# Kernel tuning notes

Measured on AMD Instinct MI355X. Metric: run time of the kernel, lower is better.

Reference implementation:

```python
import jax, jax.numpy as jnp
from jax import lax

D_MODEL = 1024
BATCH = 8
SEQ = 2048
DEPTH = 2

CTX_LEN = 256
GRID_W = 64
N_MOD = 9
D_FF = 2816
EPS = 1e-6
A_HEADS = 4
A_HEAD_DIM = 128
A_WIDTH = A_HEADS * A_HEAD_DIM
MLSTM_CHUNK = 128
CONV_W = 3
B_GROUPS = 4
B_GROUP_DIM = 128
B_WIDTH = B_GROUPS * B_GROUP_DIM
SGU_CHUNK = 128
EVEN_IN = 4 * A_WIDTH + 4 * A_HEADS + 2 * B_WIDTH
EVEN_MIX = A_WIDTH + B_WIDTH
C_HEADS = 16
C_KV_HEADS = 4
C_GROUP = C_HEADS // C_KV_HEADS
C_HEAD_DIM = 64
WINDOW = 128
ATTN_BLOCK = 128
ODD_QKV = (C_HEADS + 2 * C_KV_HEADS) * C_HEAD_DIM
ROPE_BASE = 10000.0
N_EVEN = (DEPTH + 1) // 2
N_ODD = DEPTH // 2


f32 = jnp.float32


def _rms_norm(t):
    tf = t.astype(f32)
    return (tf * lax.rsqrt(jnp.mean(tf * tf, axis=-1, keepdims=True) + EPS)).astype(t.dtype)


def _modulation(s, w, b):
    m = s @ w + b
    return m.reshape(s.shape[0], N_MOD, 1, D_MODEL)


def _modulate(h, shift, scale):
    return _rms_norm(h) * (1.0 + scale) + shift


def _swiglu(h, w_in, w_out):
    g, u = jnp.split(h @ w_in, 2, axis=-1)
    return (jax.nn.silu(g) * u) @ w_out


def _axial_rope_tables(T):
    rows = T // GRID_W
    row, col = jnp.meshgrid(jnp.arange(rows), jnp.arange(GRID_W), indexing='ij')
    n_freq = C_HEAD_DIM // 4
    inv = ROPE_BASE ** (-jnp.arange(n_freq, dtype=f32) / n_freq)
    ang = jnp.concatenate([row.reshape(-1, 1).astype(f32) * inv,
                           col.reshape(-1, 1).astype(f32) * inv], axis=-1)
    return jnp.cos(ang), jnp.sin(ang)


def _apply_rope(t, cos, sin):
    x1, x2 = t[..., 0::2], t[..., 1::2]
    cs = cos[None, :, None, :].astype(t.dtype)
    sn = sin[None, :, None, :].astype(t.dtype)
    return jnp.stack([x1 * cs - x2 * sn, x1 * sn + x2 * cs], axis=-1).reshape(t.shape)


def _centred_depthwise_conv(x, w):
    C = x.shape[-1]
    return lax.conv_general_dilated(x, w[:, None, :].astype(x.dtype), window_strides=(1,),
                                    padding=[(CONV_W // 2, CONV_W // 2)],
                                    dimension_numbers=('NWC', 'WIO', 'NWC'),
                                    feature_group_count=C)


def _zero_state(B_):
    return (jnp.zeros((B_, A_HEADS, A_HEAD_DIM, A_HEAD_DIM), f32),
            jnp.zeros((B_, A_HEADS, A_HEAD_DIM), f32),
            jnp.zeros((B_, A_HEADS), f32))


def _mlstm_chunkwise(q, k, v, ig, lf, state):
    B_, H, T, d = q.shape
    L = MLSTM_CHUNK
    N = T // L
    q = q.reshape(B_, H, N, L, d)
    k = k.reshape(B_, H, N, L, d)
    v = v.reshape(B_, H, N, L, d)
    ig = ig.reshape(B_, H, N, L)
    b = jnp.cumsum(lf.reshape(B_, H, N, L), axis=-1)
    g = b[..., -1]
    a = g[..., None] - b + ig
    m_loc = jnp.max(a, axis=-1)
    w = jnp.exp(a - m_loc[..., None])
    C_loc = jnp.einsum('bhnl,bhnld,bhnle->bhnde', w, k, v)
    n_loc = jnp.einsum('bhnl,bhnld->bhnd', w, k)

    def step(carry, xs):
        C, n, m = carry
        g_j, m_loc_j, C_loc_j, n_loc_j = xs
        m_new = jnp.maximum(g_j + m, m_loc_j)
        dec = jnp.exp(g_j + m - m_new)
        add = jnp.exp(m_loc_j - m_new)
        C_new = dec[..., None, None] * C + add[..., None, None] * C_loc_j
        n_new = dec[..., None] * n + add[..., None] * n_loc_j
        return (C_new, n_new, m_new), (C, n, m)

    xs = (jnp.moveaxis(g, 2, 0), jnp.moveaxis(m_loc, 2, 0),
          jnp.moveaxis(C_loc, 2, 0), jnp.moveaxis(n_loc, 2, 0))
    final, (C_prev, n_prev, m_prev) = lax.scan(step, state, xs)
    C_prev = jnp.moveaxis(C_prev, 0, 2)
    n_prev = jnp.moveaxis(n_prev, 0, 2)
    m_prev = jnp.moveaxis(m_prev, 0, 2)

    e = b + m_prev[..., None]
    tril = jnp.tril(jnp.ones((L, L), dtype=bool))
    Dm = jnp.where(tril, b[..., :, None] - b[..., None, :] + ig[..., None, :], -jnp.inf)
    m_t = jnp.maximum(e, jnp.max(Dm, axis=-1))
    S = jnp.einsum('bhntd,bhnsd->bhnts', q, k) * jnp.exp(Dm - m_t[..., None])
    inter = jnp.exp(e - m_t)
    num = (jnp.einsum('bhnts,bhnse->bhnte', S, v)
           + inter[..., None] * jnp.einsum('bhntd,bhnde->bhnte', q, C_prev))
    den = jnp.sum(S, axis=-1) + inter * jnp.einsum('bhntd,bhnd->bhnt', q, n_prev)
    h = num / jnp.maximum(jnp.abs(den), jnp.exp(-m_t))[..., None]
    return h.reshape(B_, H, T, d), final


def _flip(ts):
    return tuple(jnp.flip(t, axis=2) for t in ts)


def _even_stream_inputs(n, w_in, conv_w, gate_b):
    B_, T, _ = n.shape
    p = n @ w_in
    qk, v, o, gates, uv = jnp.split(
        p, [2 * A_WIDTH, 3 * A_WIDTH, 4 * A_WIDTH, 4 * A_WIDTH + 4 * A_HEADS], axis=-1)
    q, k = jnp.split(jax.nn.silu(_centred_depthwise_conv(qk, conv_w)), 2, axis=-1)

    def heads(t):
        return t.reshape(B_, T, A_HEADS, A_HEAD_DIM).transpose(0, 2, 1, 3).astype(f32)

    q, k, v = heads(q), heads(k) * (A_HEAD_DIM ** -0.5), heads(v)
    gt = (gates.astype(f32) + gate_b.reshape(-1).astype(f32)).reshape(B_, T, 4, A_HEADS).transpose(2, 0, 3, 1)
    fwd = (gt[0], jax.nn.log_sigmoid(gt[1]))
    bwd = (gt[2], jax.nn.log_sigmoid(gt[3]))
    return (q, k, v), fwd, bwd, o, uv


def _spatial_gating(uv, norm_g, ws, sb):
    u, v = jnp.split(jax.nn.gelu(uv), 2, axis=-1)
    v = _rms_norm(v) * norm_g
    B_, T, _ = v.shape
    vb = v.reshape(B_, T // SGU_CHUNK, SGU_CHUNK, B_GROUPS, B_GROUP_DIM)
    mixed = jnp.einsum('gpq,bnqgc->bnpgc', ws, vb) + sb.T[:, :, None]
    return u * mixed.reshape(B_, T, B_WIDTH)


def _even_output(hsum, o, uv, mnorm, sgu_g, ws, sb, w_out):
    B_, H, T, d = hsum.shape
    hn = hsum * lax.rsqrt(jnp.mean(hsum * hsum, axis=-1, keepdims=True) + EPS) * mnorm[None, :, None, :].astype(f32)
    h_a = jax.nn.sigmoid(o) * hn.transpose(0, 2, 1, 3).reshape(B_, T, A_WIDTH).astype(o.dtype)
    h_b = _spatial_gating(uv, sgu_g, ws, sb)
    return jnp.concatenate([h_a, h_b], axis=-1) @ w_out


def _even_mixer(nx, nc, w_in, w_out, conv_w, gate_b, mnorm, sgu_g, ws, sb, need_ctx):
    qkv_c, fw_c, bw_c, o_c, uv_c = _even_stream_inputs(nc, w_in, conv_w, gate_b)
    qkv_x, fw_x, bw_x, o_x, uv_x = _even_stream_inputs(nx, w_in, conv_w, gate_b)
    zero = _zero_state(nx.shape[0])
    hc_f, st_f = _mlstm_chunkwise(*qkv_c, *fw_c, zero)
    hc_b, st_b = _mlstm_chunkwise(*_flip(qkv_c), *_flip(bw_c), zero)
    hx_f, _ = _mlstm_chunkwise(*qkv_x, *fw_x, st_f)
    hx_b, _ = _mlstm_chunkwise(*_flip(qkv_x), *_flip(bw_x), st_b)
    yx = _even_output(hx_f + jnp.flip(hx_b, axis=2), o_x, uv_x, mnorm, sgu_g, ws, sb, w_out)
    yc = None
    if need_ctx:
        yc = _even_output(hc_f + jnp.flip(hc_b, axis=2), o_c, uv_c, mnorm, sgu_g, ws, sb, w_out)
    return yx, yc


def _softmax_with_sink(sink, *scores):
    ref = scores[0]
    s0 = jnp.broadcast_to(sink[None, :, :, None, None].astype(f32), ref.shape[:-1] + (1,))
    p = jax.nn.softmax(jnp.concatenate([s0] + [s.astype(f32) for s in scores], axis=-1), axis=-1)
    parts = []
    off = 1
    for s in scores:
        parts.append(p[..., off:off + s.shape[-1]])
        off += s.shape[-1]
    return parts


def _window_attention(q, k, v, kc, vc, sink):
    B_, T, _, _ = q.shape
    nb = T // ATTN_BLOCK
    scale = C_HEAD_DIM ** -0.5
    qb = (q * scale).reshape(B_, nb, ATTN_BLOCK, C_KV_HEADS, C_GROUP, C_HEAD_DIM).transpose(1, 0, 2, 3, 4, 5)
    pad = ((0, 0), (ATTN_BLOCK, ATTN_BLOCK), (0, 0), (0, 0))
    kp, vp = jnp.pad(k, pad), jnp.pad(v, pad)
    offs = jnp.arange(ATTN_BLOCK)
    band_offs = jnp.arange(3 * ATTN_BLOCK) - ATTN_BLOCK

    def block(args):
        qj, j = args
        start = j * ATTN_BLOCK
        kj = lax.dynamic_slice_in_dim(kp, start, 3 * ATTN_BLOCK, axis=1)
        vj = lax.dynamic_slice_in_dim(vp, start, 3 * ATTN_BLOCK, axis=1)
        qpos = start + offs
        kpos = start + band_offs
        valid = (jnp.abs(qpos[:, None] - kpos[None, :]) <= WINDOW) & (kpos[None, :] >= 0) & (kpos[None, :] < T)
        s_band = jnp.where(valid, jnp.einsum('bqhgd,bkhd->bhgqk', qj, kj).astype(f32), -jnp.inf)
        s_ctx = jnp.einsum('bqhgd,bkhd->bhgqk', qj, kc)
        p_ctx, p_band = _softmax_with_sink(sink, s_ctx, s_band)
        return (jnp.einsum('bhgqk,bkhd->bqhgd', p_ctx.astype(vc.dtype), vc)
                + jnp.einsum('bhgqk,bkhd->bqhgd', p_band.astype(vj.dtype), vj))

    out = lax.map(block, (qb, jnp.arange(nb)))
    return out.transpose(1, 0, 2, 3, 4, 5).reshape(B_, T, C_HEADS * C_HEAD_DIM)


def _context_attention(qc, kc, vc, sink):
    B_, Tc = qc.shape[:2]
    q = (qc * (C_HEAD_DIM ** -0.5)).reshape(B_, Tc, C_KV_HEADS, C_GROUP, C_HEAD_DIM)
    (p,) = _softmax_with_sink(sink, jnp.einsum('bqhgd,bkhd->bhgqk', q, kc))
    return jnp.einsum('bhgqk,bkhd->bqhgd', p.astype(vc.dtype), vc).reshape(B_, Tc, C_HEADS * C_HEAD_DIM)


def _odd_mixer(nx, nc, w_qkv, w_out, sink, cos, sin, need_ctx):
    B_, T, _ = nx.shape
    Tc = nc.shape[1]
    qdim = C_HEADS * C_HEAD_DIM
    kvdim = C_KV_HEADS * C_HEAD_DIM
    q, k, v = jnp.split(nx @ w_qkv, [qdim, qdim + kvdim], axis=-1)
    q = _apply_rope(q.reshape(B_, T, C_HEADS, C_HEAD_DIM), cos, sin)
    k = _apply_rope(k.reshape(B_, T, C_KV_HEADS, C_HEAD_DIM), cos, sin)
    v = v.reshape(B_, T, C_KV_HEADS, C_HEAD_DIM)
    kc, vc = jnp.split(nc @ w_qkv[:, qdim:], 2, axis=-1)
    kc = kc.reshape(B_, Tc, C_KV_HEADS, C_HEAD_DIM)
    vc = vc.reshape(B_, Tc, C_KV_HEADS, C_HEAD_DIM)
    sink = sink.reshape(C_KV_HEADS, C_GROUP)
    yx = _window_attention(q, k, v, kc, vc, sink) @ w_out
    yc = None
    if need_ctx:
        qc = (nc @ w_qkv[:, :qdim]).reshape(B_, Tc, C_HEADS, C_HEAD_DIM)
        yc = _context_attention(qc, kc, vc, sink) @ w_out
    return yx, yc


def setup_inputs(seed: int = 0) -> dict:
    key = jax.random.key(seed)
    ks = jax.random.split(key, 20)
    D = D_MODEL

    def nrm(k, shape, scale):
        return jax.random.normal(k, shape, jnp.float32) * scale
# ... rest of the reference not shown
```

## Files before the change

### kernel.hip

```cpp
#include <hip/hip_runtime.h>
#include <hip/hip_cooperative_groups.h>
#include <cstdio>
#include <cstdint>
namespace cg = cooperative_groups;
namespace pg8 {
#define PG8_LAS __attribute__((address_space(3)))
typedef unsigned short bf16_t;
typedef short bf16x8 __attribute__((ext_vector_type(8)));
typedef float f32x4 __attribute__((ext_vector_type(4)));
typedef unsigned u32x4 __attribute__((ext_vector_type(4)));
constexpr int BM = 256, BK = 64, HALF = 128, HTB = HALF * BK * 2  , STAGE_BYTES = 8 * HTB, NXCD = 8, WGM = 8;

__host__ __device__ __forceinline__ int lds_byte(int r, int c) { const int st = (r >> 4) * 2 + (c >> 5), rr = r & 15, cc = c & 31, ob = rr * 64 + cc * 2; return st * 1024 + (ob ^ (((ob >> 9) & 1) << 5)); }
__host__ __device__ __forceinline__ void stage_rc(int b, int& R, int& C) { const int st = b / 1024, sb = b % 1024, swz = sb ^ (((sb >> 9) & 1) << 5); R = (st >> 1) * 16 + swz / 64; C = (st & 1) * 32 + (swz % 64) / 2; }
__host__ __device__ __forceinline__ int perm32(int rho) { const int n = rho >> 4, i = rho & 15; return 8 * (i >> 2) + 4 * n + (i & 3); }

struct Unit { int pm, pn, k0, nt; };
struct Gemm { const bf16_t* A; const bf16_t* Bt; int M, N, K; };

struct StaticOrder {
    int nM, nN, nwg, G, c, ntf;
    __host__ __device__ void init(int M, int N, int G_, int c_, int K_) { nM = M / BM; nN = N / BM; nwg = nM * nN; G = G_; c = c_; ntf = K_ / BK; }
    __host__ __device__ __forceinline__ bool next(int i, Unit& u) const {
        const long L = (long)i * G + c; if (L >= nwg) return false;
// ... 374 lines not shown
    int tid_ = threadIdx.x; asm volatile("" : "+v"(tid_)); const int tid = tid_, lane = tid & 63, wid = __builtin_amdgcn_readfirstlane(tid >> 6), G = gridDim.x;
    unsigned char* ws = KA(ws);
    {
        LAS float* s = (LAS float*)lds;
        LAS float* red = (LAS float*)(lds + 36864);
        for (int i = tid; i < 9 * 1024; i += NTHREADS) { const float v = (i < 8192) ? KA(c)[i] : KA(c_ctx)[i - 8192]; s[i] = v / (1.f + expf(-v)); }
        __syncthreads();
        float* mod = (float*)(ws + WS_MOD);
        for (int tile = blockIdx.x; tile < 288; tile += G) {
            const int l = tile / 144, cg = tile % 144, n = cg * 64 + lane, kg = wid;
            float acc[9];
#pragma unroll
            for (int bi = 0; bi < 9; ++bi) acc[bi] = 0.f;
            const float* wp = KA(ada_w) + ((size_t)l * 1024 + kg * 128) * 9216 + n;
#pragma unroll 4
            for (int kk = 0; kk < 128; ++kk) {
                const float w = wp[(size_t)kk * 9216];
#pragma unroll
                for (int bi = 0; bi < 9; ++bi) acc[bi] += s[bi * 1024 + kg * 128 + kk] * w;
            }
#pragma unroll
            for (int bi = 0; bi < 9; ++bi) red[(kg * 9 + bi) * 64 + lane] = acc[bi];
            __syncthreads();
            for (int i = tid; i < 576; i += NTHREADS) {
                const int bi = i >> 6, cc = i & 63; float sum = 0.f;
#pragma unroll
                for (int k2 = 0; k2 < 8; ++k2) sum += red[(k2 * 9 + bi) * 64 + cc];
                mod[((size_t)l * 9 + bi) * 9216 + cg * 64 + cc] = sum + KA(ada_b)[l * 9216 + cg * 64 + cc];
            }
            __syncthreads();
        }
    }
    {
        const int gt = blockIdx.x * NTHREADS + tid, GT = G * NTHREADS;
        float* wg = (float*)(ws + WS_WG);
        for (int i = gt; i < 16 * 1024; i += GT) { const int g = i >> 10, k = i & 1023; wg[i] = KA(even_w_in)[(size_t)k * 3088 + 2048 + g]; }
        float* rope = (float*)(ws + WS_ROPE);
        for (int i = gt; i < 64 * 16; i += GT) { const int pos = i >> 4, f = i & 15; const float inv = powf(10000.f, -(float)f / 16.f); const float ang = (float)pos * inv; rope[2 * i] = cosf(ang); rope[2 * i + 1] = sinf(ang); }
    }
    convert_group(lds, 0, blockIdx.x * 8, G * 8);
    if (G <= 64) { convert_group(lds, 1, blockIdx.x * 8, G * 8); convert_group(lds, 2, blockIdx.x * 8, G * 8); convert_group(lds, 3, blockIdx.x * 8, G * 8); }
}

template <bool GATES>
__device__ __forceinline__ void norm_phase(LAS unsigned char* lds, const float* hx, const float* hc, bf16_t* A0, const float* modl, int shift_i, int scale_i, int nrows,
                                           const float* wg, const float* gate_b, float* gates, float* copy_c) {
    int tid_ = threadIdx.x; asm volatile("" : "+v"(tid_)); const int tid = tid_, lane = tid & 63, wid = __builtin_amdgcn_readfirstlane(tid >> 6), G = gridDim.x;
    LAS float* wgs = (LAS float*)lds;
    if (GATES) { for (int i = tid; i < 16 * 1024 / 4; i += NTHREADS) ((LAS f32x4*)wgs)[i] = ((const f32x4*)wg)[i]; __syncthreads(); }
    const int R0 = blockIdx.x * 8 + wid, RS = G * 8;
    f32x4 vn[4], pn[4];
#define NORM_LOAD(R_) do { const bool isx_ = (R_) < MX; const float* src_ = isx_ ? hx + (size_t)(R_) * D : hc + (size_t)((R_) - MX) * D; \
        _Pragma("unroll") for (int j = 0; j < 4; ++j) { vn[j] = *(const f32x4*)(src_ + 256 * j + 4 * lane); \
            pn[j] = (copy_c && !isx_) ? *(const f32x4*)(copy_c + (size_t)((R_) - MX) * D + 256 * j + 4 * lane) : (f32x4){0.f, 0.f, 0.f, 0.f}; } } while (0)
    if (R0 < nrows) NORM_LOAD(R0);
    for (int R = R0; R < nrows; R += RS) {
        const bool isx = R < MX;
        const int bi = isx ? (R >> 11) : 8;
        const float* mb = modl + (size_t)bi * 9216;
        f32x4 v[4]; float ss = 0.f;
#pragma unroll
        for (int j = 0; j < 4; ++j) { v[j] = vn[j] + pn[j];
            if (copy_c && !isx) *(f32x4*)((float*)hc + (size_t)(R - MX) * D + 256 * j + 4 * lane) = v[j];
            ss += (v[j][0] * v[j][0] + v[j][1] * v[j][1]) + (v[j][2] * v[j][2] + v[j][3] * v[j][3]); }
        if (R + RS < nrows) NORM_LOAD(R + RS);
        const float rstd = 1.0f / sqrtf(wave_sum(ss) * (1.f / D) + EPS);
#pragma unroll
        for (int j = 0; j < 4; ++j) {
            const f32x4 sc = *(const f32x4*)(mb + scale_i * 1024 + 256 * j + 4 * lane), sh = *(const f32x4*)(mb + shift_i * 1024 + 256 * j + 4 * lane);
            v[j] = v[j] * rstd * (sc + 1.f) + sh;
            u32x2 w; w.x = pk2(v[j][0], v[j][1]); w.y = pk2(v[j][2], v[j][3]);
            *(u32x2*)(A0 + (size_t)R * D + 256 * j + 4 * lane) = w;
        }
        if (GATES) {
            float mine = 0.f;
#pragma unroll 1
            for (int g = 0; g < 16; ++g) {
                float d = 0.f;
#pragma unroll
                for (int j = 0; j < 4; ++j) { const f32x4 w = *(const LAS f32x4*)(wgs + g * 1024 + 256 * j + 4 * lane); d += (v[j][0] * w[0] + v[j][1] * w[1]) + (v[j][2] * w[2] + v[j][3] * w[3]); }
                d = wave_sum(d);
                if (lane == g) mine = d;
            }
            if (lane < 16) gates[(size_t)R * 16 + lane] = mine + gate_b[lane];
        }
    }
    if (GATES) __syncthreads();
}

__device__ __forceinline__ void qkprep_phase(LAS unsigned char* lds, const bf16_t* P, const float* convw, bf16_t* Qc, bf16_t* Kc, bf16_t* KcT) {
    int tid_ = threadIdx.x; asm volatile("" : "+v"(tid_)); const int tid = tid_;
    constexpr int LD = 136;
    LAS bf16_t* Tt = (LAS bf16_t*)lds;
    LAS float* cw = (LAS float*)(lds + 34816);
    const int seg = tid & 15;
    for (int unit = blockIdx.x; unit < 576; unit += gridDim.x) {
        const int h = unit & 3, gc = unit >> 2, n = gc % 18, b = gc / 18;
        const int sbase = n < 2 ? MX + b * CTXL : b * SEQ, T = n < 2 ? CTXL : SEQ, t0 = n < 2 ? n * 128 : (n - 2) * 128;
        for (int i = tid; i < 768; i += NTHREADS) { const int qk = i / 384, j = (i % 384) >> 7, ch = i & 127; cw[i] = convw[j * 1024 + qk * 512 + h * 128 + ch]; }
        __syncthreads();
#pragma unroll 1
        for (int it = 0; it < 4; ++it) {
            const int l = (tid + NTHREADS * it) >> 4;
            const int tin = t0 + l;
            const size_t R = (size_t)(sbase + tin);
            const bf16_t* pr = P + R * NEV + h * 128 + seg * 8;
            const u32x4 z = (u32x4){0u, 0u, 0u, 0u};
#pragma unroll
            for (int qk = 0; qk < 2; ++qk) {
                const bf16_t* pp = pr + qk * 512;
                const u32x4 c0 = *(const u32x4*)pp; const u32x4 pv = tin > 0 ? *(const u32x4*)(pp - NEV) : z; const u32x4 nx = tin < T - 1 ? *(const u32x4*)(pp + NEV) : z;
                float y[8];
#pragma unroll
                for (int hf = 0; hf < 2; ++hf) {
                    const f32x4 w0 = *(const LAS f32x4*)(cw + (qk * 3 + 0) * 128 + seg * 8 + 4 * hf), w1 = *(const LAS f32x4*)(cw + (qk * 3 + 1) * 128 + seg * 8 + 4 * hf), w2v = *(const LAS f32x4*)(cw + (qk * 3 + 2) * 128 + seg * 8 + 4 * hf);
                    y[4 * hf + 0] = w0[0] * bflo(pv[2 * hf]) + w1[0] * bflo(c0[2 * hf]) + w2v[0] * bflo(nx[2 * hf]);
                    y[4 * hf + 1] = w0[1] * bfhi(pv[2 * hf]) + w1[1] * bfhi(c0[2 * hf]) + w2v[1] * bfhi(nx[2 * hf]);
                    y[4 * hf + 2] = w0[2] * bflo(pv[2 * hf + 1]) + w1[2] * bflo(c0[2 * hf + 1]) + w2v[2] * bflo(nx[2 * hf + 1]);
                    y[4 * hf + 3] = w0[3] * bfhi(pv[2 * hf + 1]) + w1[3] * bfhi(c0[2 * hf + 1]) + w2v[3] * bfhi(nx[2 * hf + 1]);
                }
                const float scl = qk ? 0.08838834764831845f : 1.f;
                u32x4 o;
#pragma unroll
                for (int w2 = 0; w2 < 4; ++w2) o[w2] = pk2(silu_f(y[2 * w2]) * scl, silu_f(y[2 * w2 + 1]) * scl);
                *(u32x4*)((qk ? Kc : Qc) + R * 512 + h * 128 + seg * 8) = o;
                if (qk) {
#pragma unroll
                    for (int w2 = 0; w2 < 4; ++w2) { Tt[(seg * 8 + 2 * w2) * LD + l] = (bf16_t)(o[w2] & 0xffffu); Tt[(seg * 8 + 2 * w2 + 1) * LD + l] = (bf16_t)(o[w2] >> 16); }
                }
            }
        }
        __syncthreads();
#pragma unroll
        for (int it = 0; it < 4; ++it) { const int i = tid + NTHREADS * it; const int d = i >> 4, sg = i & 15;
            *(u32x4*)(KcT + ((size_t)unit * 128 + d) * 128 + sg * 8) = *(const LAS u32x4*)(Tt + d * LD + sg * 8); }
        __syncthreads();
    }
}

__device__ __forceinline__ void mlstm_phase(LAS unsigned char* lds, const bf16_t* P, const float* gates, const bf16_t* Qc, const bf16_t* Kc, const bf16_t* KcT, bf16_t* Hdir) {
    int tid_ = threadIdx.x; asm volatile("" : "+v"(tid_)); const int tid = tid_, lane = tid & 63, wid = __builtin_amdgcn_readfirstlane(tid >> 6), r = lane & 15, q = lane >> 4;
    constexpr int LD = 136, LDB = LD * 2;
    constexpr int OFF_Q = 0, OFF_K = 34816, OFF_KT = 69632, OFF_VT = 104448, OFF_VW = 113152, OFF_CT = 121856, OFF_SC = 130560;
    LAS bf16_t* Qs = (LAS bf16_t*)(lds + OFF_Q); LAS bf16_t* Ks = (LAS bf16_t*)(lds + OFF_K); LAS bf16_t* Kt = (LAS bf16_t*)(lds + OFF_KT);
    LAS bf16_t* Vt = (LAS bf16_t*)(lds + OFF_VT); LAS bf16_t* Vw = (LAS bf16_t*)(lds + OFF_VW); LAS bf16_t* Ct = (LAS bf16_t*)(lds + OFF_CT);
    LAS float* sc = (LAS float*)(lds + OFF_SC);
    LAS float* qn = sc + 1536; LAS float* nvec = sc + 1664;
    for (int unit = blockIdx.x; unit < 256; unit += gridDim.x) {
        const int es = unit & 3, dir = (unit >> 2) & 1, h = (unit >> 3) & 3, b = unit >> 5;
        for (int i = tid; i < 32 * LD / 2; i += NTHREADS) ((LAS unsigned*)Ct)[i] = 0u;
        if (tid < 128) nvec[tid] = 0.f;
        f32x4 Cacc[2]; Cacc[0] = (f32x4){0.f, 0.f, 0.f, 0.f}; Cacc[1] = Cacc[0];
        float m_state = 0.f;
        u32x4 pq[4], pvv; float pgi[2], pgf[2];
        const unsigned voffq = (unsigned)(((tid >> 4) * 512 + (tid & 15) * 8) * 2), vofft = (unsigned)(((tid >> 4) * 128 + (tid & 15) * 8) * 2);
#define MLSTM_CHUNK_INFO(ci_, n_, gc_, rb_) do { if ((ci_) < 2) n_ = dir ? 1 - (ci_) : (ci_); else n_ = dir ? 19 - (ci_) : (ci_); gc_ = b * 18 + n_; rb_ = n_ < 2 ? MX + b * CTXL + n_ * 128 : b * SEQ + (n_ - 2) * 128; } while (0)
#define MLSTM_PREFETCH(ci_) do { int n2, gc2, rb2; MLSTM_CHUNK_INFO(ci_, n2, gc2, rb2); \
            const bf16_t* qg = Qc + (size_t)rb2 * 512 + h * 128; (void)gc2; \
            _Pragma("unroll") for (int it = 0; it < 4; ++it) { \
                pq[it] = *(const u32x4*)((const char*)(qg + it * 16384) + voffq); } \
            pvv = *(const u32x4*)(P + (size_t)(rb2 + (tid >> 2)) * NEV + 1024 + h * 128 + es * 32 + (tid & 3) * 8); } while (0)
#define MLSTM_LOAD_GATES(ci_) do { int n3, gc3, rb3; MLSTM_CHUNK_INFO(ci_, n3, gc3, rb3); (void)gc3; \
            _Pragma("unroll") for (int hf = 0; hf < 2; ++hf) { const int l = lane + 64 * hf; const int R = rb3 + (dir ? 127 - l : l); \
                pgi[hf] = gates[(size_t)R * 16 + dir * 8 + h]; pgf[hf] = gates[(size_t)R * 16 + dir * 8 + 4 + h]; } } while (0)
#define MLSTM_SCALARS(D_) do { LAS float* rowf_ = (D_); LAS float* dmb_ = (D_) + 128; LAS float* inter_ = (D_) + 256; LAS float* wl_ = (D_) + 384; LAS float* en_ = (D_) + 512; LAS float* misc_ = (D_) + 640; \
            float ig[2], bc[2]; \
            _Pragma("unroll") for (int hf = 0; hf < 2; ++hf) { ig[hf] = pgi[hf]; const float fg = pgf[hf]; bc[hf] = fminf(fg, 0.f) - log1pf(expf(-fabsf(fg))); } \
            _Pragma("unroll") for (int off = 1; off < 64; off <<= 1) { const float t0 = __shfl_up(bc[0], off), t1 = __shfl_up(bc[1], off); if (lane >= off) { bc[0] += t0; bc[1] += t1; } } \
            bc[1] += __shfl(bc[0], 63); \
            const float g_ = __shfl(bc[1], 63); \
            const float d0 = ig[0] - bc[0], d1 = ig[1] - bc[1]; \
            float p0 = d0, p1 = d1; \
            _Pragma("unroll") for (int off = 1; off < 64; off <<= 1) { const float t0 = __shfl_up(p0, off), t1 = __shfl_up(p1, off); if (lane >= off) { p0 = fmaxf(p0, t0); p1 = fmaxf(p1, t1); } } \
            p1 = fmaxf(p1, __shfl(p0, 63)); \
            const float a0 = g_ + d0, a1 = g_ + d1; \
            const float mloc = wave_max(fmaxf(a0, a1)); \
            const float m_new = fmaxf(g_ + m_state, mloc); \
            const float dec_ = expf(g_ + m_state - m_new); \
            const float mt0 = bc[0] + fmaxf(m_state, p0), mt1 = bc[1] + fmaxf(m_state, p1); \
            const int i0 = dir ? 127 - lane : lane, i1 = dir ? 63 - lane : lane + 64; \
            rowf_[i0] = bc[0] - mt0; rowf_[i1] = bc[1] - mt1; \
            dmb_[i0] = d0; dmb_[i1] = d1; \
            inter_[i0] = expf(bc[0] + m_state - mt0); inter_[i1] = expf(bc[1] + m_state - mt1); \
            wl_[i0] = expf(a0 - m_new); wl_[i1] = expf(a1 - m_new); \
            en_[i0] = expf(-mt0); en_[i1] = expf(-mt1); \
            if (lane == 0) misc_[0] = dec_; \
            m_state = m_new; } while (0)
        const bool swave = wid == (dir ? 7 : 0);
        if (swave) { MLSTM_LOAD_GATES(0); MLSTM_SCALARS(sc); MLSTM_LOAD_GATES(1); }
        MLSTM_PREFETCH(0);
        __syncthreads();
        for (int ci = 0; ci < 18; ++ci) {
            int wc_ = wid, dc_ = dir; asm volatile("" : "+s"(wc_), "+s"(dc_)); const int widc = wc_, dirc = dc_;
            int n, gc, rbase;
            MLSTM_CHUNK_INFO(ci, n, gc, rbase);
            LAS float* scb = sc + (ci & 1) * 768;
            LAS float* rowf = scb; LAS float* dmb = scb + 128; LAS float* inter = scb + 256; LAS float* wl = scb + 384; LAS float* en = scb + 512; LAS float* misc = scb + 640;
            u32x4 pk[4], pt[4];
            { const bf16_t* kg = Kc + (size_t)rbase * 512 + h * 128; const bf16_t* tg = KcT + (size_t)(gc * 4 + h) * 128 * 128;
#pragma unroll
              for (int it = 0; it < 4; ++it) pk[it] = *(const u32x4*)((const char*)(kg + it * 16384) + voffq);
#pragma unroll
              for (int it = 0; it < 4; ++it) pt[it] = *(const u32x4*)((const char*)(tg + it * 4096) + vofft); }
#pragma unroll
            for (int it = 0; it < 4; ++it) { const int i = tid + NTHREADS * it; const int row = i >> 4, sg = i & 15; *(LAS u32x4*)(Qs + row * LD + sg * 8) = pq[it]; }
#pragma unroll
            for (int it = 0; it < 4; ++it) { const int i = tid + NTHREADS * it; const int row = i >> 4, sg = i & 15; *(LAS u32x4*)(Ks + row * LD + sg * 8) = pk[it]; }
            __syncthreads();
            const float dec = misc[0];
            {
                const int t = tid >> 2, sg = tid & 3;
                const u32x4 vv = pvv;
                const float w = wl[t];
#pragma unroll
                for (int w2 = 0; w2 < 4; ++w2) {
                    Vt[(sg * 8 + 2 * w2) * LD + t] = (bf16_t)(vv[w2] & 0xffffu); Vt[(sg * 8 + 2 * w2 + 1) * LD + t] = (bf16_t)(vv[w2] >> 16);
                    Vw[(sg * 8 + 2 * w2) * LD + t] = f2bf(bflo(vv[w2]) * w); Vw[(sg * 8 + 2 * w2 + 1) * LD + t] = f2bf(bfhi(vv[w2]) * w);
                }
            }
            f32x4 sacc[8];
            {
                bf16x8 af[4];
#pragma unroll
                for (int ks = 0; ks < 4; ++ks) af[ks] = ldsfrag(lds + OFF_Q + (16 * wid + r) * LDB + (32 * ks + 8 * q) * 2);
#pragma unroll
                for (int jb = 0; jb < 8; ++jb) {
                    sacc[jb] = (f32x4){0.f, 0.f, 0.f, 0.f};
                    if (dirc ? (jb >= widc) : (jb <= widc)) {
#pragma unroll
                        for (int ks = 0; ks < 4; ++ks) sacc[jb] = mfma16(af[ks], ldsfrag(lds + OFF_K + (16 * jb + r) * LDB + (32 * ks + 8 * q) * 2), sacc[jb]);
                    }
                }
            }
            {
                const int t = tid >> 2, part = tid & 3; float s = 0.f;
#pragma unroll
                for (int i = 0; i < 4; ++i) {
                    const u32x4 qv = *(const LAS u32x4*)(Qs + t * LD + part * 32 + i * 8);
                    const f32x4 n0 = *(const LAS f32x4*)(nvec + part * 32 + i * 8), n1 = *(const LAS f32x4*)(nvec + part * 32 + i * 8 + 4);
                    s += bflo(qv[0]) * n0[0] + bfhi(qv[0]) * n0[1] + bflo(qv[1]) * n0[2] + bfhi(qv[1]) * n0[3] + bflo(qv[2]) * n1[0] + bfhi(qv[2]) * n1[1] + bflo(qv[3]) * n1[2] + bfhi(qv[3]) * n1[3];
                }
                s += dppf<0xB1>(s); s += dppf<0x4E>(s);
                if (part == 0) qn[t] = s;
            }
#pragma unroll
            for (int it = 0; it < 4; ++it) { const int i = tid + NTHREADS * it; *(LAS u32x4*)(Kt + (i >> 4) * LD + (i & 15) * 8) = pt[it]; }
            __syncthreads();
            if (swave && ci + 1 < 18) { MLSTM_SCALARS(sc + ((ci + 1) & 1) * 768); if (ci + 2 < 18) MLSTM_LOAD_GATES(ci + 2); }
            LAS bf16_t* Ss = Ks;
            float rs[4] = {0.f, 0.f, 0.f, 0.f};
            {
                const f32x4 rf = *(const LAS f32x4*)(rowf + 16 * wid + 4 * q);
                const int zb = dirc ? ((widc & 1) ? widc - 1 : -1) : ((widc & 1) ? -1 : widc + 1);
#pragma unroll
                for (int jb = 0; jb < 8; ++jb) {
                    if (dirc ? (jb >= widc) : (jb <= widc)) {
                        const int s = 16 * jb + r; const float dm = dmb[s];
#pragma unroll
                        for (int reg = 0; reg < 4; ++reg) { const int t = 16 * wid + 4 * q + reg;
                            const bool ok = dirc ? (s >= t) : (s <= t);
                            const float v = ok ? sacc[jb][reg] * __expf(rf[reg] + dm) : 0.f;
                            rs[reg] += v; Ss[t * LD + s] = f2bf(v); }
                    } else if (jb == zb) {
#pragma unroll
                        for (int reg = 0; reg < 4; ++reg) Ss[(16 * wid + 4 * q + reg) * LD + 16 * jb + r] = 0;
                    }
                }
#pragma unroll
                for (int reg = 0; reg < 4; ++reg) rs[reg] = row16_sum(rs[reg]);
            }
            {
                const int kh = widc >> 1;
                const f32x4 it4 = *(const LAS f32x4*)(inter + 16 * wid + 4 * q), qn4 = *(const LAS f32x4*)(qn + 16 * wid + 4 * q), en4 = *(const LAS f32x4*)(en + 16 * wid + 4 * q);
                bf16x8 qf[4];
#pragma unroll
                for (int ks = 0; ks < 4; ++ks) qf[ks] = ldsfrag(lds + OFF_Q + (16 * wid + r) * LDB + (32 * ks + 8 * q) * 2);
#pragma unroll
                for (int nt = 0; nt < 2; ++nt) {
                    f32x4 a1 = (f32x4){0.f, 0.f, 0.f, 0.f}, a2 = a1;
#pragma unroll
                    for (int ks = 0; ks < 4; ++ks) {
                        if (dirc ? (ks >= kh) : (ks <= kh)) a1 = mfma16(ldsfrag(lds + OFF_K + (16 * wid + r) * LDB + (32 * ks + 8 * q) * 2), ldsfrag(lds + OFF_VT + (16 * nt + r) * LDB + (32 * ks + 8 * q) * 2), a1);
                        a2 = mfma16(qf[ks], ldsfrag(lds + OFF_CT + (16 * nt + r) * LDB + (32 * ks + 8 * q) * 2), a2);
                    }
#pragma unroll
                    for (int reg = 0; reg < 4; ++reg) {
                        const int t = 16 * wid + 4 * q + reg;
                        const float den = rs[reg] + it4[reg] * qn4[reg];
                        const float hv = (a1[reg] + it4[reg] * a2[reg]) / fmaxf(fabsf(den), en4[reg]);
                        Hdir[((size_t)dir * MT + rbase + t) * 512 + h * 128 + es * 32 + 16 * nt + r] = f2bf(hv);
                    }
                }
            }
            asm volatile("" ::: "memory");
            if (ci + 1 < 18) MLSTM_PREFETCH(ci + 1);
            asm volatile("" ::: "memory");
            {
                bf16x8 kf[4];
#pragma unroll
                for (int ks = 0; ks < 4; ++ks) kf[ks] = ldsfrag(lds + OFF_KT + (16 * wid + r) * LDB + (32 * ks + 8 * q) * 2);
#pragma unroll
                for (int nt = 0; nt < 2; ++nt) {
                    Cacc[nt] = Cacc[nt] * dec;
#pragma unroll
                    for (int ks = 0; ks < 4; ++ks) Cacc[nt] = mfma16(kf[ks], ldsfrag(lds + OFF_VW + (16 * nt + r) * LDB + (32 * ks + 8 * q) * 2), Cacc[nt]);
                }
            }
            float nnew;
            {
                const int d = tid >> 2, part = tid & 3; float s = 0.f;
#pragma unroll
                for (int i = 0; i < 4; ++i) {
                    const u32x4 kv = *(const LAS u32x4*)(Kt + d * LD + part * 32 + i * 8);
                    const f32x4 w0 = *(const LAS f32x4*)(wl + part * 32 + i * 8), w1 = *(const LAS f32x4*)(wl + part * 32 + i * 8 + 4);
                    s += bflo(kv[0]) * w0[0] + bfhi(kv[0]) * w0[1] + bflo(kv[1]) * w0[2] + bfhi(kv[1]) * w0[3] + bflo(kv[2]) * w1[0] + bfhi(kv[2]) * w1[1] + bflo(kv[3]) * w1[2] + bfhi(kv[3]) * w1[3];
                }
                s += dppf<0xB1>(s); s += dppf<0x4E>(s);
                nnew = dec * nvec[d] + s;
            }
            __syncthreads();
#pragma unroll
            for (int nt = 0; nt < 2; ++nt) { u32x2 w; w.x = pk2(Cacc[nt][0], Cacc[nt][1]); w.y = pk2(Cacc[nt][2], Cacc[nt][3]); *(LAS u32x2*)(Ct + (16 * nt + r) * LD + 16 * wid + 4 * q) = w; }
            if ((tid & 3) == 0) nvec[tid >> 2] = nnew;
        }
        __syncthreads();
    }
}

__device__ __forceinline__ void sgu_phase(LAS unsigned char* lds, const bf16_t* P, const float* sgu_norm, const float* sgu_ws, const float* sgu_b, bf16_t* A1) {
    int tid_ = threadIdx.x; asm volatile("" : "+v"(tid_)); const int tid = tid_, lane = tid & 63, wid = __builtin_amdgcn_readfirstlane(tid >> 6), r = lane & 15, q = lane >> 4;
    constexpr int LD = 136, LDB = LD * 2, OFF_W = 0, OFF_V = 34816, OFF_R = 69632;
    LAS bf16_t* Ws = (LAS bf16_t*)(lds + OFF_W); LAS bf16_t* Vt = (LAS bf16_t*)(lds + OFF_V); LAS float* rstd = (LAS float*)(lds + OFF_R);
    for (int unit = (int)gridDim.x - 1 - (int)blockIdx.x; unit < 144; unit += gridDim.x) {
        const int n = unit % 18, b = unit / 18;
        const int rbase = n < 2 ? MX + b * CTXL + n * 128 : b * SEQ + (n - 2) * 128;
        {
            const int tok = tid >> 2, part = tid & 3; float ss = 0.f;
            const bf16_t* pv = P + (size_t)(rbase + tok) * NEV + 2560 + part * 128;
#pragma unroll 4
            for (int i = 0; i < 16; ++i) { const u32x4 w = *(const u32x4*)(pv + i * 8);
#pragma unroll
                for (int k = 0; k < 4; ++k) { const float a0 = gelu_tanh(bflo(w[k])), a1 = gelu_tanh(bfhi(w[k])); ss += a0 * a0 + a1 * a1; } }
            ss += dppf<0xB1>(ss); ss += dppf<0x4E>(ss);
            if (part == 0) rstd[tok] = 1.0f / sqrtf(ss * (1.f / 512.f) + EPS);
        }
#pragma unroll 1
        for (int g = 0; g < 4; ++g) {
#pragma unroll
            for (int it = 0; it < 4; ++it) { const int i = tid + NTHREADS * it; const int p = i >> 4, sg = i & 15;
                const float* wp = sgu_ws + ((size_t)g * 128 + p) * 128 + sg * 8; const f32x4 w0 = *(const f32x4*)wp, w1 = *(const f32x4*)(wp + 4);
                u32x4 o; o.x = pk2(w0[0], w0[1]); o.y = pk2(w0[2], w0[3]); o.z = pk2(w1[0], w1[1]); o.w = pk2(w1[2], w1[3]);
                *(LAS u32x4*)(Ws + p * LD + sg * 8) = o; }
            if (g == 0) __syncthreads();
#pragma unroll
            for (int it = 0; it < 4; ++it) { const int i = tid + NTHREADS * it; const int tq = i >> 4, sg = i & 15;
                const u32x4 w = *(const u32x4*)(P + (size_t)(rbase + tq) * NEV + 2560 + g * 128 + sg * 8);
                const float rq = rstd[tq];
                const f32x4 g0 = *(const f32x4*)(sgu_norm + g * 128 + sg * 8), g1 = *(const f32x4*)(sgu_norm + g * 128 + sg * 8 + 4);
                Vt[(sg * 8 + 0) * LD + tq] = f2bf(gelu_tanh(bflo(w[0])) * rq * g0[0]); Vt[(sg * 8 + 1) * LD + tq] = f2bf(gelu_tanh(bfhi(w[0])) * rq * g0[1]);
                Vt[(sg * 8 + 2) * LD + tq] = f2bf(gelu_tanh(bflo(w[1])) * rq * g0[2]); Vt[(sg * 8 + 3) * LD + tq] = f2bf(gelu_tanh(bfhi(w[1])) * rq * g0[3]);
                Vt[(sg * 8 + 4) * LD + tq] = f2bf(gelu_tanh(bflo(w[2])) * rq * g1[0]); Vt[(sg * 8 + 5) * LD + tq] = f2bf(gelu_tanh(bfhi(w[2])) * rq * g1[1]);
                Vt[(sg * 8 + 6) * LD + tq] = f2bf(gelu_tanh(bflo(w[3])) * rq * g1[2]); Vt[(sg * 8 + 7) * LD + tq] = f2bf(gelu_tanh(bfhi(w[3])) * rq * g1[3]); }
            __syncthreads();
            {
                bf16x8 wf[4];
#pragma unroll
                for (int ks = 0; ks < 4; ++ks) wf[ks] = ldsfrag(lds + OFF_W + (16 * wid + r) * LDB + (32 * ks + 8 * q) * 2);
                const float sbp = sgu_b[g * 128 + 16 * wid + r];
                const size_t R = (size_t)(rbase + 16 * wid + r);
#pragma unroll
                for (int jb = 0; jb < 8; ++jb) {
                    f32x4 acc = (f32x4){0.f, 0.f, 0.f, 0.f};
#pragma unroll
                    for (int ks = 0; ks < 4; ++ks) acc = mfma16(ldsfrag(lds + OFF_V + (16 * jb + r) * LDB + (32 * ks + 8 * q) * 2), wf[ks], acc);
                    const u32x2 uu = *(const u32x2*)(P + R * NEV + 2048 + g * 128 + 16 * jb + 4 * q);
                    u32x2 w; w.x = pk2(gelu_tanh(bflo(uu.x)) * (acc[0] + sbp), gelu_tanh(bfhi(uu.x)) * (acc[1] + sbp)); w.y = pk2(gelu_tanh(bflo(uu.y)) * (acc[2] + sbp), gelu_tanh(bfhi(uu.y)) * (acc[3] + sbp));
                    *(u32x2*)(A1 + R * D + 512 + g * 128 + 16 * jb + 4 * q) = w;
                }
            }
            __syncthreads();
        }
    }
}

__device__ __forceinline__ void combine_phase(const bf16_t* Hdir, const bf16_t* P, const float* mnorm, bf16_t* A1) {
    int tid_ = threadIdx.x; asm volatile("" : "+v"(tid_)); const int tid = tid_, lane = tid & 63, wid = __builtin_amdgcn_readfirstlane(tid >> 6);
    for (int R = blockIdx.x * 8 + wid; R < MT; R += gridDim.x * 8) {
        const int col = lane * 8;
        const u32x4 h0 = *(const u32x4*)(Hdir + (size_t)R * 512 + col), h1 = *(const u32x4*)(Hdir + ((size_t)MT + R) * 512 + col);
        float a[8];
#pragma unroll
        for (int k = 0; k < 4; ++k) { a[2 * k] = bflo(h0[k]) + bflo(h1[k]); a[2 * k + 1] = bfhi(h0[k]) + bfhi(h1[k]); }
        float ss = 0.f;
#pragma unroll
        for (int k = 0; k < 8; ++k) ss += a[k] * a[k];
        ss = row16_sum(ss);
        const float rstd = 1.0f / sqrtf(ss * (1.f / 128.f) + EPS);
        const f32x4 m0 = *(const f32x4*)(mnorm + col), m1 = *(const f32x4*)(mnorm + col + 4);
        const u32x4 ov = *(const u32x4*)(P + (size_t)R * NEV + 1536 + col);
        u32x4 w;
        w.x = pk2(sigmoid_f(bflo(ov[0])) * a[0] * rstd * m0[0], sigmoid_f(bfhi(ov[0])) * a[1] * rstd * m0[1]);
        w.y = pk2(sigmoid_f(bflo(ov[1])) * a[2] * rstd * m0[2], sigmoid_f(bfhi(ov[1])) * a[3] * rstd * m0[3]);
        w.z = pk2(sigmoid_f(bflo(ov[2])) * a[4] * rstd * m1[0], sigmoid_f(bfhi(ov[2])) * a[5] * rstd * m1[1]);
        w.w = pk2(sigmoid_f(bflo(ov[3])) * a[6] * rstd * m1[2], sigmoid_f(bfhi(ov[3])) * a[7] * rstd * m1[3]);
        *(u32x4*)(A1 + (size_t)R * D + col) = w;
    }
}

__device__ __forceinline__ void attn_phase(LAS unsigned char* lds, const bf16_t* QKV, const float* sink, bf16_t* A1) {
    int tid_ = threadIdx.x; asm volatile("" : "+v"(tid_)); const int tid = tid_, lane = tid & 63, wid = __builtin_amdgcn_readfirstlane(tid >> 6), r = lane & 15, q = lane >> 4;
    constexpr int LK = 72, LKB = LK * 2, BUFB = 18432, OFF_V = 9216;
    for (int unit = blockIdx.x; unit < 512; unit += gridDim.x) {
        asm volatile("" : "+s"(QKV), "+s"(A1));
        const int hk = unit & 3, j = (unit >> 2) & 15, b = unit >> 6;
        const int g = wid >> 1, hq = hk * 4 + g, tok0 = (wid & 1) * 64;
        const int qrow0 = b * SEQ + j * 128 + tok0;
        bf16x8 qf[4][2];
#pragma unroll
        for (int mt = 0; mt < 4; ++mt)
#pragma unroll
            for (int ks = 0; ks < 2; ++ks) qf[mt][ks] = *(const bf16x8*)(QKV + (size_t)(qrow0 + 16 * mt + r) * NQKV + hq * 64 + 32 * ks + 8 * q);
        float mrun[4], lrun[4]; f32x4 oacc[4][4];
        const float sk = sink[hq];
#pragma unroll
        for (int mt = 0; mt < 4; ++mt) { mrun[mt] = sk; lrun[mt] = 1.f;
#pragma unroll
            for (int dt = 0; dt < 4; ++dt) oacc[dt][mt] = (f32x4){0.f, 0.f, 0.f, 0.f}; }
        const int tlast = (j == 15) ? 7 : 9;
        u32x4 kvn, vvn;
        const unsigned voffk = (unsigned)(((tid >> 3) * NQKV + (tid & 7) * 8) * 2);
#define ATTN_TILE_ROW(ti_) ((ti_) < 4 ? MX + b * CTXL + (ti_) * 64 : b * SEQ + (j - 1 + (((ti_) - 4) >> 1)) * 128 + (((ti_) - 4) & 1) * 64)
#define ATTN_NEXT(ti_) ((j == 0 && (ti_) == 3) ? 6 : (ti_) + 1)
#define ATTN_LOAD(ti_) do { const char* kp_ = (const char*)(QKV + (size_t)ATTN_TILE_ROW(ti_) * NQKV + 1024 + hk * 64); kvn = *(const u32x4*)(kp_ + voffk); vvn = *(const u32x4*)(kp_ + 512 + voffk); } while (0)
#define ATTN_STORE(buf_) do { const int key_ = tid >> 3, sg_ = tid & 7; LAS bf16_t* Kd_ = (LAS bf16_t*)(lds + (buf_) * BUFB); LAS bf16_t* Vd_ = (LAS bf16_t*)(lds + (buf_) * BUFB + OFF_V); \
            *(LAS u32x4*)(Kd_ + key_ * LK + sg_ * 8) = kvn; \
            _Pragma("unroll") for (int w2 = 0; w2 < 4; ++w2) { Vd_[(sg_ * 8 + 2 * w2) * LK + key_] = (bf16_t)(vvn[w2] & 0xffffu); Vd_[(sg_ * 8 + 2 * w2 + 1) * LK + key_] = (bf16_t)(vvn[w2] >> 16); } } while (0)
        ATTN_LOAD(0);
        __syncthreads();
        ATTN_STORE(0);
        ATTN_LOAD(1);
        int ti = 0, idx = 0;
        for (;;) {
            __syncthreads();
            const int buf = idx & 1, tnext = ATTN_NEXT(ti);
// ... 306 lines not shown
```

Before: 2.232 ms.

## Keep mLSTM intra-chunk scores in registers and prefetch K/KT with Q

The mLSTM chunk loop now computes the transposed score tile (K·Q^T) per wave and keeps the gated scores packed in registers as the B operand of the next MFMA. This removes the LDS round trip of the score matrix and one __syncthreads. The K and K^T chunk loads move into the previous iteration's prefetch, which hides their global latency. Output stores become packed 64-bit writes and the normaliser is computed as one reciprocal per row. In exchange the kernel holds more live registers, which may lower occupancy, and the transposed fragment layout has to be exactly right.

```diff
diff --git a/kernel.hip b/kernel.hip
--- a/kernel.hip
+++ b/kernel.hip
@@ -550,13 +550,13 @@
         if (tid < 128) nvec[tid] = 0.f;
         f32x4 Cacc[2]; Cacc[0] = (f32x4){0.f, 0.f, 0.f, 0.f}; Cacc[1] = Cacc[0];
         float m_state = 0.f;
-        u32x4 pq[4], pvv; float pgi[2], pgf[2];
+        u32x4 pq[4], pk[4], pt[4], pvv; float pgi[2], pgf[2];
         const unsigned voffq = (unsigned)(((tid >> 4) * 512 + (tid & 15) * 8) * 2), vofft = (unsigned)(((tid >> 4) * 128 + (tid & 15) * 8) * 2);
 #define MLSTM_CHUNK_INFO(ci_, n_, gc_, rb_) do { if ((ci_) < 2) n_ = dir ? 1 - (ci_) : (ci_); else n_ = dir ? 19 - (ci_) : (ci_); gc_ = b * 18 + n_; rb_ = n_ < 2 ? MX + b * CTXL + n_ * 128 : b * SEQ + (n_ - 2) * 128; } while (0)
 #define MLSTM_PREFETCH(ci_) do { int n2, gc2, rb2; MLSTM_CHUNK_INFO(ci_, n2, gc2, rb2); \
-            const bf16_t* qg = Qc + (size_t)rb2 * 512 + h * 128; (void)gc2; \
+            const bf16_t* qg = Qc + (size_t)rb2 * 512 + h * 128; const bf16_t* kg2 = Kc + (size_t)rb2 * 512 + h * 128; const bf16_t* tg2 = KcT + (size_t)(gc2 * 4 + h) * 128 * 128; \
             _Pragma("unroll") for (int it = 0; it < 4; ++it) { \
-                pq[it] = *(const u32x4*)((const char*)(qg + it * 16384) + voffq); } \
+                pq[it] = *(const u32x4*)((const char*)(qg + it * 16384) + voffq); pk[it] = *(const u32x4*)((const char*)(kg2 + it * 16384) + voffq); pt[it] = *(const u32x4*)((const char*)(tg2 + it * 4096) + vofft); } \
             pvv = *(const u32x4*)(P + (size_t)(rb2 + (tid >> 2)) * NEV + 1024 + h * 128 + es * 32 + (tid & 3) * 8); } while (0)
 #define MLSTM_LOAD_GATES(ci_) do { int n3, gc3, rb3; MLSTM_CHUNK_INFO(ci_, n3, gc3, rb3); (void)gc3; \
             _Pragma("unroll") for (int hf = 0; hf < 2; ++hf) { const int l = lane + 64 * hf; const int R = rb3 + (dir ? 127 - l : l); \
@@ -591,21 +591,11 @@
         for (int ci = 0; ci < 18; ++ci) {
             int wc_ = wid, dc_ = dir; asm volatile("" : "+s"(wc_), "+s"(dc_)); const int widc = wc_, dirc = dc_;
             int n, gc, rbase;
-            MLSTM_CHUNK_INFO(ci, n, gc, rbase);
+            MLSTM_CHUNK_INFO(ci, n, gc, rbase); (void)gc;
             LAS float* scb = sc + (ci & 1) * 768;
             LAS float* rowf = scb; LAS float* dmb = scb + 128; LAS float* inter = scb + 256; LAS float* wl = scb + 384; LAS float* en = scb + 512; LAS float* misc = scb + 640;
-            u32x4 pk[4], pt[4];
-            { const bf16_t* kg = Kc + (size_t)rbase * 512 + h * 128; const bf16_t* tg = KcT + (size_t)(gc * 4 + h) * 128 * 128;
-#pragma unroll
-              for (int it = 0; it < 4; ++it) pk[it] = *(const u32x4*)((const char*)(kg + it * 16384) + voffq);
-#pragma unroll
-              for (int it = 0; it < 4; ++it) pt[it] = *(const u32x4*)((const char*)(tg + it * 4096) + vofft); }
 #pragma unroll
             for (int it = 0; it < 4; ++it) { const int i = tid + NTHREADS * it; const int row = i >> 4, sg = i & 15; *(LAS u32x4*)(Qs + row * LD + sg * 8) = pq[it]; }
-#pragma unroll
-            for (int it = 0; it < 4; ++it) { const int i = tid + NTHREADS * it; const int row = i >> 4, sg = i & 15; *(LAS u32x4*)(Ks + row * LD + sg * 8) = pk[it]; }
-            __syncthreads();
-            const float dec = misc[0];
             {
                 const int t = tid >> 2, sg = tid & 3;
                 const u32x4 vv = pvv;
@@ -616,20 +606,11 @@
                     Vw[(sg * 8 + 2 * w2) * LD + t] = f2bf(bflo(vv[w2]) * w); Vw[(sg * 8 + 2 * w2 + 1) * LD + t] = f2bf(bfhi(vv[w2]) * w);
                 }
             }
-            f32x4 sacc[8];
-            {
-                bf16x8 af[4];
-#pragma unroll
-                for (int ks = 0; ks < 4; ++ks) af[ks] = ldsfrag(lds + OFF_Q + (16 * wid + r) * LDB + (32 * ks + 8 * q) * 2);
-#pragma unroll
-                for (int jb = 0; jb < 8; ++jb) {
-                    sacc[jb] = (f32x4){0.f, 0.f, 0.f, 0.f};
-                    if (dirc ? (jb >= widc) : (jb <= widc)) {
-#pragma unroll
-                        for (int ks = 0; ks < 4; ++ks) sacc[jb] = mfma16(af[ks], ldsfrag(lds + OFF_K + (16 * jb + r) * LDB + (32 * ks + 8 * q) * 2), sacc[jb]);
-                    }
-                }
-            }
+#pragma unroll
+            for (int it = 0; it < 4; ++it) { const int i = tid + NTHREADS * it; const int row = i >> 4, sg = i & 15; *(LAS u32x4*)(Ks + row * LD + sg * 8) = pk[it]; *(LAS u32x4*)(Kt + row * LD + sg * 8) = pt[it]; }
+            __syncthreads();
+            const float dec = misc[0];
+            if (swave && ci + 1 < 18) { MLSTM_SCALARS(sc + ((ci + 1) & 1) * 768); if (ci + 2 < 18) MLSTM_LOAD_GATES(ci + 2); }
             {
                 const int t = tid >> 2, part = tid & 3; float s = 0.f;
 #pragma unroll
@@ -641,53 +622,49 @@
                 s += dppf<0xB1>(s); s += dppf<0x4E>(s);
                 if (part == 0) qn[t] = s;
             }
-#pragma unroll
-            for (int it = 0; it < 4; ++it) { const int i = tid + NTHREADS * it; *(LAS u32x4*)(Kt + (i >> 4) * LD + (i & 15) * 8) = pt[it]; }
-            __syncthreads();
-            if (swave && ci + 1 < 18) { MLSTM_SCALARS(sc + ((ci + 1) & 1) * 768); if (ci + 2 < 18) MLSTM_LOAD_GATES(ci + 2); }
-            LAS bf16_t* Ss = Ks;
-            float rs[4] = {0.f, 0.f, 0.f, 0.f};
+            bf16x8 qfr[4];
+#pragma unroll
+            for (int ks = 0; ks < 4; ++ks) qfr[ks] = ldsfrag(lds + OFF_Q + (16 * wid + r) * LDB + (32 * ks + 8 * q) * 2);
+            u32x2 pw[8]; float rs = 0.f;
             {
-                const f32x4 rf = *(const LAS f32x4*)(rowf + 16 * wid + 4 * q);
-                const int zb = dirc ? ((widc & 1) ? widc - 1 : -1) : ((widc & 1) ? -1 : widc + 1);
+                const float rf = rowf[16 * wid + r]; const int t = 16 * wid + r;
 #pragma unroll
                 for (int jb = 0; jb < 8; ++jb) {
+                    pw[jb].x = 0u; pw[jb].y = 0u;
                     if (dirc ? (jb >= widc) : (jb <= widc)) {
-                        const int s = 16 * jb + r; const float dm = dmb[s];
-#pragma unroll
-                        for (int reg = 0; reg < 4; ++reg) { const int t = 16 * wid + 4 * q + reg;
-                            const bool ok = dirc ? (s >= t) : (s <= t);
-                            const float v = ok ? sacc[jb][reg] * __expf(rf[reg] + dm) : 0.f;
-                            rs[reg] += v; Ss[t * LD + s] = f2bf(v); }
-                    } else if (jb == zb) {
-#pragma unroll
-                        for (int reg = 0; reg < 4; ++reg) Ss[(16 * wid + 4 * q + reg) * LD + 16 * jb + r] = 0;
+                        f32x4 acc = (f32x4){0.f, 0.f, 0.f, 0.f};
+#pragma unroll
+                        for (int ks = 0; ks < 4; ++ks) acc = mfma16(ldsfrag(lds + OFF_K + (16 * jb + r) * LDB + (32 * ks + 8 * q) * 2), qfr[ks], acc);
+                        const f32x4 dm = *(const LAS f32x4*)(dmb + 16 * jb + 4 * q);
+                        float v[4];
+#pragma unroll
+                        for (int reg = 0; reg < 4; ++reg) { const int sidx = 16 * jb + 4 * q + reg; const bool ok = dirc ? (sidx >= t) : (sidx <= t);
+                            v[reg] = ok ? acc[reg] * __expf(rf + dm[reg]) : 0.f; }
+                        rs += (v[0] + v[1]) + (v[2] + v[3]);
+                        pw[jb].x = pk2(v[0], v[1]); pw[jb].y = pk2(v[2], v[3]);
                     }
                 }
-#pragma unroll
-                for (int reg = 0; reg < 4; ++reg) rs[reg] = row16_sum(rs[reg]);
+                rs += __shfl_xor(rs, 16); rs += __shfl_xor(rs, 32);
             }
             {
-                const int kh = widc >> 1;
-                const f32x4 it4 = *(const LAS f32x4*)(inter + 16 * wid + 4 * q), qn4 = *(const LAS f32x4*)(qn + 16 * wid + 4 * q), en4 = *(const LAS f32x4*)(en + 16 * wid + 4 * q);
-                bf16x8 qf[4];
-#pragma unroll
-                for (int ks = 0; ks < 4; ++ks) qf[ks] = ldsfrag(lds + OFF_Q + (16 * wid + r) * LDB + (32 * ks + 8 * q) * 2);
+                const int kh = widc >> 1, t = 16 * wid + r;
+                const float it_ = inter[t], den = rs + it_ * qn[t];
+                const float inv = 1.f / fmaxf(fabsf(den), en[t]);
 #pragma unroll
                 for (int nt = 0; nt < 2; ++nt) {
                     f32x4 a1 = (f32x4){0.f, 0.f, 0.f, 0.f}, a2 = a1;
 #pragma unroll
-                    for (int ks = 0; ks < 4; ++ks) {
-                        if (dirc ? (ks >= kh) : (ks <= kh)) a1 = mfma16(ldsfrag(lds + OFF_K + (16 * wid + r) * LDB + (32 * ks + 8 * q) * 2), ldsfrag(lds + OFF_VT + (16 * nt + r) * LDB + (32 * ks + 8 * q) * 2), a1);
-                        a2 = mfma16(qf[ks], ldsfrag(lds + OFF_CT + (16 * nt + r) * LDB + (32 * ks + 8 * q) * 2), a2);
+                    for (int a4 = 0; a4 < 4; ++a4) {
+                        if (dirc ? (a4 >= kh) : (a4 <= kh)) {
+                            const u32x2 lo = *(const LAS u32x2*)(lds + OFF_VT + (16 * nt + r) * LDB + (32 * a4 + 4 * q) * 2), hi = *(const LAS u32x2*)(lds + OFF_VT + (16 * nt + r) * LDB + (32 * a4 + 16 + 4 * q) * 2);
+                            u32x4 va; va.x = lo.x; va.y = lo.y; va.z = hi.x; va.w = hi.y;
+                            u32x4 pb; pb.x = pw[2 * a4].x; pb.y = pw[2 * a4].y; pb.z = pw[2 * a4 + 1].x; pb.w = pw[2 * a4 + 1].y;
+                            a1 = mfma16(__builtin_bit_cast(bf16x8, va), __builtin_bit_cast(bf16x8, pb), a1);
+                        }
+                        a2 = mfma16(ldsfrag(lds + OFF_CT + (16 * nt + r) * LDB + (32 * a4 + 8 * q) * 2), qfr[a4], a2);
                     }
-#pragma unroll
-                    for (int reg = 0; reg < 4; ++reg) {
-                        const int t = 16 * wid + 4 * q + reg;
-                        const float den = rs[reg] + it4[reg] * qn4[reg];
-                        const float hv = (a1[reg] + it4[reg] * a2[reg]) / fmaxf(fabsf(den), en4[reg]);
-                        Hdir[((size_t)dir * MT + rbase + t) * 512 + h * 128 + es * 32 + 16 * nt + r] = f2bf(hv);
-                    }
+                    u32x2 w; w.x = pk2((a1[0] + it_ * a2[0]) * inv, (a1[1] + it_ * a2[1]) * inv); w.y = pk2((a1[2] + it_ * a2[2]) * inv, (a1[3] + it_ * a2[3]) * inv);
+                    *(u32x2*)(Hdir + ((size_t)dir * MT + rbase + t) * 512 + h * 128 + es * 32 + 16 * nt + 4 * q) = w;
                 }
             }
             asm volatile("" ::: "memory");
```

Result: no change. 2.224 ms (-0.4%).
